# Kernel optimization log

Hardware: AMD Instinct MI355X
Metric: run time of the kernel (lower is better)

The kernel has to match this reference:

```python
"""Hybrid diffusion / flow-matching backbone: DEPTH layers over latent tokens with an un-noised context prefix.

Inputs:  x (BATCH, SEQ, D_MODEL) latent tokens on a row-major grid of width GRID_W,
         c (BATCH, D_MODEL) conditioning vector, ctx (BATCH, CTX_LEN, D_MODEL) context tokens,
         c_ctx (D_MODEL,) learned conditioning vector for context tokens, plus per-layer weights.
Output:  (BATCH, SEQ, D_MODEL) latent stream after DEPTH layers.

Each layer (same weights for context and latent tokens, adaLN modulation from SiLU(c) or SiLU(c_ctx)):
  1. macaron half-step SwiGLU FFN (residual weight 1/2, adaLN gate)
  2. parallel token mixers on one normalised input through ONE combined input projection:
       A: grouped-query attention, QK-RMSNorm, 2-D axial rotary (latent only), 128-query block sweep
       B: differential attention (two softmax maps, learned lambda, per-head RMSNorm, (1-lambda_init))
       C: Fourier mixing: real part of 2-D DFT over (positions, group channels) per channel group
     each branch -> D_MODEL, merged by per-channel sigmoid gates (one per branch), one output projection
  3. macaron half-step SwiGLU FFN
Latent queries attend in one softmax to all latent keys plus all context keys; context queries attend
only to context keys; the Fourier mixer treats context and latent as separate sequences.
"""
import math
import jax, jax.numpy as jnp
from jax import lax

D_MODEL = 1024
BATCH = 2
SEQ = 8192
DEPTH = 2

GRID_W = 64
CTX_LEN = 256
HEAD_DIM = 64
A_HEADS = 8
A_KV_HEADS = 2
A_GROUP = A_HEADS // A_KV_HEADS
B_HEADS = 4
B_V_DIM = 2 * HEAD_DIM
C_GROUPS = 4
C_GROUP_DIM = 128
N_BRANCH = 3
BRANCH_W = 512
A_Q_W = A_HEADS * HEAD_DIM
A_KV_W = A_KV_HEADS * HEAD_DIM
B_QK_W = B_HEADS * 2 * HEAD_DIM
B_V_W = B_HEADS * B_V_DIM
C_W = C_GROUPS * C_GROUP_DIM
GATE_W = N_BRANCH * D_MODEL
IN_W = A_Q_W + 2 * A_KV_W + 2 * B_QK_W + B_V_W + C_W + GATE_W
D_FF = ((8 * D_MODEL // 3 + 127) // 128) * 128
N_MOD = 9
Q_BLOCK = 128
ROPE_THETA = 10000.0
EPS = 1e-6


def rmsnorm(x, g):
    xf = x.astype(jnp.float32)
    y = xf * lax.rsqrt(jnp.mean(xf * xf, axis=-1, keepdims=True) + EPS)
    return (y * g.astype(jnp.float32)).astype(x.dtype)


def modulate(x, shift, scale):
    return x * (1 + scale[:, None, :]) + shift[:, None, :]


def swiglu(x, wi, wo):
    g, u = jnp.split(x @ wi, 2, axis=-1)
    return (jax.nn.silu(g) * u) @ wo


def ffn_half(h, m, k, g_norm, wi, wo):
    hn = modulate(rmsnorm(h, g_norm), m[3 * k], m[3 * k + 1])
    return h + 0.5 * m[3 * k + 2][:, None, :] * swiglu(hn, wi, wo)


def axial_rope(n_tok):
    rows = n_tok // GRID_W
    row = jnp.repeat(jnp.arange(rows, dtype=jnp.float32), GRID_W)
    col = jnp.tile(jnp.arange(GRID_W, dtype=jnp.float32), rows)
    n_freq = HEAD_DIM // 4
    inv = jnp.power(ROPE_THETA, -jnp.arange(n_freq, dtype=jnp.float32) / n_freq)
    ang = jnp.concatenate([row[:, None] * inv, col[:, None] * inv], axis=-1)
    return jnp.cos(ang), jnp.sin(ang)


def apply_rope(x, cos, sin):
    shp = (1, x.shape[1]) + (1,) * (x.ndim - 3) + (x.shape[-1] // 2,)
    cs = cos.reshape(shp).astype(x.dtype)
    sn = sin.reshape(shp).astype(x.dtype)
    x1, x2 = jnp.split(x, 2, axis=-1)
    return jnp.concatenate([x1 * cs - x2 * sn, x1 * sn + x2 * cs], axis=-1)


def split_projection(z):
    sizes = (A_Q_W, A_KV_W, A_KV_W, B_QK_W, B_QK_W, B_V_W, C_W)
    idx = []
    o = 0
    for s in sizes:
        o += s
        idx.append(o)
    return jnp.split(z, idx, axis=-1)


def project_tokens(hn, w_in, qk_g, cos, sin):
    bn, n = hn.shape[:2]
    qa, ka, va, qb, kb, vb, uc, gl = split_projection(hn @ w_in)
    qa = rmsnorm(qa.reshape(bn, n, A_KV_HEADS, A_GROUP, HEAD_DIM), qk_g[0])
    ka = rmsnorm(ka.reshape(bn, n, A_KV_HEADS, HEAD_DIM), qk_g[1])
    va = va.reshape(bn, n, A_KV_HEADS, HEAD_DIM)
    qb = rmsnorm(qb.reshape(bn, n, B_HEADS, 2, HEAD_DIM), qk_g[2])
    kb = rmsnorm(kb.reshape(bn, n, B_HEADS, 2, HEAD_DIM), qk_g[3])
    vb = vb.reshape(bn, n, B_HEADS, B_V_DIM)
    if cos is not None:
        qa = apply_rope(qa, cos, sin)
        ka = apply_rope(ka, cos, sin)
        qb = apply_rope(qb, cos, sin)
        kb = apply_rope(kb, cos, sin)
    uc = uc.reshape(bn, n, C_GROUPS, C_GROUP_DIM)
    return qa, ka, va, qb, kb, vb, uc, gl


def gqa_attend(q, k, v):
    s = jnp.einsum('bqhgd,bkhd->bhgqk', q.astype(jnp.float32) * HEAD_DIM ** -0.5, k.astype(jnp.float32))
    p = jax.nn.softmax(s, axis=-1)
    return jnp.einsum('bhgqk,bkhd->bqhgd', p.astype(v.dtype), v)


def diff_attend(q, k, v, lam):
    s = jnp.einsum('bqhmd,bkhmd->bhmqk', q.astype(jnp.float32) * HEAD_DIM ** -0.5, k.astype(jnp.float32))
    p = jax.nn.softmax(s, axis=-1)
    p = p[:, :, 0] - lam * p[:, :, 1]
    return jnp.einsum('bhqk,bkhe->bqhe', p.astype(v.dtype), v)


def sweep_query_blocks(fn, q):
    bn, s = q.shape[:2]
    nb = s // Q_BLOCK
    blocks = jnp.moveaxis(q.reshape((bn, nb, Q_BLOCK) + q.shape[2:]), 1, 0)
    out = jnp.moveaxis(lax.map(fn, blocks), 0, 1)
    return out.reshape((bn, s) + out.shape[3:])


def diff_lambda(lp, lam_init):
    lpf = lp.astype(jnp.float32)
    return jnp.exp(jnp.sum(lpf[0] * lpf[1])) - jnp.exp(jnp.sum(lpf[2] * lpf[3])) + lam_init


def fourier_mix(u):
    f = jnp.fft.fft2(u.astype(jnp.float32), axes=(1, 3), norm='ortho')
    return jnp.real(f).astype(u.dtype)


def merge_branches(ya, yb, yc, gl, w_branch, w_out):
    bn, n = ya.shape[:2]
    br = jnp.stack([ya.reshape(bn, n, BRANCH_W), yb.reshape(bn, n, BRANCH_W), yc.reshape(bn, n, BRANCH_W)], axis=2)
    proj = jnp.einsum('bnie,ied->bnid', br, w_branch)
    gates = jax.nn.sigmoid(gl.reshape(bn, n, N_BRANCH, D_MODEL))
    return jnp.sum(gates * proj, axis=2) @ w_out


def setup_inputs(seed: int = 0) -> dict:
    key = jax.random.key(seed)
    ks = jax.random.split(key, 16)
    f32 = jnp.float32
    d = D_MODEL
    x = jax.random.normal(ks[0], (BATCH, SEQ, d), f32)
    c = jax.random.normal(ks[1], (BATCH, d), f32)
    ctx = jax.random.normal(ks[2], (BATCH, CTX_LEN, d), f32)
    c_ctx = jax.random.normal(ks[3], (d,), f32)
    w_ada = jax.random.normal(ks[4], (DEPTH, d, N_MOD * d), f32) * (0.5 * d ** -0.5)
    b_ada = jax.random.normal(ks[5], (DEPTH, N_MOD * d), f32) * 0.02
    norm_g = 1.0 + 0.05 * jax.random.normal(ks[6], (DEPTH, 3, d), f32)
    ffn_wi = jax.random.normal(ks[7], (DEPTH, 2, d, 2 * D_FF), f32) * d ** -0.5
    ffn_wo = jax.random.normal(ks[8], (DEPTH, 2, D_FF, d), f32) * D_FF ** -0.5
    w_in = jax.random.normal(ks[9], (DEPTH, d, IN_W), f32) * d ** -0.5
    qk_g = 1.0 + 0.05 * jax.random.normal(ks[10], (DEPTH, 4, HEAD_DIM), f32)
    diff_lam = 0.1 * jax.random.normal(ks[11], (DEPTH, 4, HEAD_DIM), f32)
    diff_subln_g = 1.0 + 0.05 * jax.random.normal(ks[12], (DEPTH, B_V_DIM), f32)
    w_branch = jax.random.normal(ks[13], (DEPTH, N_BRANCH, BRANCH_W, d), f32) * BRANCH_W ** -0.5
    w_out = jax.random.normal(ks[14], (DEPTH, d, d), f32) * d ** -0.5
    return {"x": x, "c": c, "ctx": ctx, "c_ctx": c_ctx, "w_ada": w_ada, "b_ada": b_ada,
            "norm_g": norm_g, "ffn_wi": ffn_wi, "ffn_wo": ffn_wo, "w_in": w_in, "qk_g": qk_g,
            "diff_lam": diff_lam, "diff_subln_g": diff_subln_g, "w_branch": w_branch, "w_out": w_out}


def reference(x, c, ctx, c_ctx, w_ada, b_ada, norm_g, ffn_wi, ffn_wo, w_in, qk_g,
              diff_lam, diff_subln_g, w_branch, w_out):
    cos, sin = axial_rope(x.shape[1])
    h, hc = x, ctx
    for l in range(DEPTH):
        last = l == DEPTH - 1
        ml = jnp.split(jax.nn.silu(c) @ w_ada[l] + b_ada[l], N_MOD, axis=-1)
        mc = jnp.split(jax.nn.silu(c_ctx)[None] @ w_ada[l] + b_ada[l], N_MOD, axis=-1)

        h = ffn_half(h, ml, 0, norm_g[l, 0], ffn_wi[l, 0], ffn_wo[l, 0])
        hc = ffn_half(hc, mc, 0, norm_g[l, 0], ffn_wi[l, 0], ffn_wo[l, 0])

        hn = modulate(rmsnorm(h, norm_g[l, 1]), ml[3], ml[4])
        hcn = modulate(rmsnorm(hc, norm_g[l, 1]), mc[3], mc[4])
        qa, ka, va, qb, kb, vb, uc, gl = project_tokens(hn, w_in[l], qk_g[l], cos, sin)
        qa_c, ka_c, va_c, qb_c, kb_c, vb_c, uc_c, gl_c = project_tokens(hcn, w_in[l], qk_g[l], None, None)
        lam_init = 0.8 - 0.6 * math.exp(-0.3 * l)
        lam = diff_lambda(diff_lam[l], lam_init)

        ka_all = jnp.concatenate([ka_c, ka], axis=1)
        va_all = jnp.concatenate([va_c, va], axis=1)
        kb_all = jnp.concatenate([kb_c, kb], axis=1)
        vb_all = jnp.concatenate([vb_c, vb], axis=1)
        ya = sweep_query_blocks(lambda qblk: gqa_attend(qblk, ka_all, va_all), qa)
        yb = sweep_query_blocks(lambda qblk: diff_attend(qblk, kb_all, vb_all, lam), qb)
        yb = rmsnorm(yb, diff_subln_g[l]) * (1.0 - lam_init)
        yc = fourier_mix(uc)
        h = h + ml[5][:, None, :] * merge_branches(ya, yb, yc, gl, w_branch[l], w_out[l])

        if not last:
            ya_c = gqa_attend(qa_c, ka_c, va_c)
            yb_c = rmsnorm(diff_attend(qb_c, kb_c, vb_c, lam), diff_subln_g[l]) * (1.0 - lam_init)
            yc_c = fourier_mix(uc_c)
            hc = hc + mc[5][:, None, :] * merge_branches(ya_c, yb_c, yc_c, gl_c, w_branch[l], w_out[l])

        h = ffn_half(h, ml, 2, norm_g[l, 2], ffn_wi[l, 1], ffn_wo[l, 1])
        if not last:
            hc = ffn_half(hc, mc, 2, norm_g[l, 2], ffn_wi[l, 1], ffn_wo[l, 1])
    return h
```

## Files before the change

kernel.hip:

```cpp
#include <hip/hip_runtime.h>
#include <hip/hip_cooperative_groups.h>
#include <hip/hip_bf16.h>
#include <cstdio>
#include <cstdint>
#include <cmath>
namespace cg = cooperative_groups;

#define LAS __attribute__((address_space(3)))
constexpr int LDS_BYTES = 147456, MISC_OFF = 131072 + 320, WTAB_OFF = MISC_OFF + 128;
__device__ __forceinline__ int lane_id() { int l; asm volatile("v_mbcnt_lo_u32_b32 %0, -1, 0\n\tv_mbcnt_hi_u32_b32 %0, -1, %0" : "=&v"(l)); return l; }
__device__ __forceinline__ unsigned hw_slot() { return (unsigned)__builtin_amdgcn_s_getreg((5 << 11) | 4) & 63u; }
__device__ __forceinline__ int my_tid() {
    extern __shared__ __attribute__((aligned(16))) unsigned char lds_raw[];
    const int w = ((volatile LAS int*)((LAS unsigned char*)lds_raw + WTAB_OFF))[hw_slot()];
    return __builtin_amdgcn_readfirstlane(w) * 64 + lane_id();
}

namespace pg8 {
#define PG8_LAS __attribute__((address_space(3)))
typedef unsigned short bf16_t;
typedef short bf16x8 __attribute__((ext_vector_type(8)));
typedef float f32x4 __attribute__((ext_vector_type(4)));
typedef unsigned u32x4 __attribute__((ext_vector_type(4)));
constexpr int BM = 256, BK = 64, HALF = 128, HTB = HALF * BK * 2  , STAGE_BYTES = 8 * HTB, NXCD = 8, WGM = 8;
// ... 339 lines not shown
    #pragma unroll
    for(int r=0;r<16;++r){const int orow=crow(r,hi);
      #pragma unroll
      for(int d0=0;d0<2;++d0)stg[orow*64+d0*32+r32]=__float2bfloat16(o[d0][r]*rli[r]);}
    asm volatile("s_waitcnt lgkmcnt(0)":::"memory");
    #pragma unroll
    for(int i=0;i<4;++i){const int row=i*8+(lane>>3),ch=lane&7; const u32x4 v=*(const u32x4*)(stg+row*64+ch*8); ATTN_STORE16(Ow+(long)row*ldo+ch*8,v);} }
  asm volatile("s_waitcnt lgkmcnt(0)\n\ts_barrier":::"memory");
  #undef DMA_K
  #undef DMA_V
  #undef CMASK
  #undef START
  #undef RESC
  #undef ROT
}
constexpr int ATTN_LDS_BYTES=LDS_BYTES;
#undef SBAR
#undef WAIT_BAR
}


constexpr int NWAVES = 8;
constexpr int DMODEL = 1024, NBATCH = 2, SEQL = 8192, CTXL = 256, RPB = SEQL + CTXL, MROWS = NBATCH * RPB, NLAYER = 2;
constexpr int DFF = 2816, NUP = 2 * DFF, INW = 5888, ZW = 5376, NMODV = 9, MODW = NMODV * DMODEL;
constexpr int ZQA = 0, ZKA = 512, ZVA = 640, ZQB = 768, ZKB = 1280, ZVB = 1792, ZGATE = 2304;
constexpr int TPB = RPB / 256;
constexpr float EPSN = 1e-6f;
constexpr int HN = 4096;

constexpr size_t MiB = 1u << 20, KiB = 1024;
// ... 329 lines not shown
        for (int q = 0; q < 4; ++q) { red[(slice * 3 + 0) * 64 + c4 * 4 + q] = a0[q]; red[(slice * 3 + 1) * 64 + c4 * 4 + q] = a1[q]; red[(slice * 3 + 2) * 64 + c4 * 4 + q] = a2[q]; }
        __syncthreads();
        if (F.tid < 192) { const int set = F.tid >> 6, col = F.tid & 63; float s = 0.f;
            for (int sl = 0; sl < 32; ++sl) s += red[(sl * 3 + set) * 64 + col];
            WSP(float, WS_MOD)[((size_t)l * 3 + set) * MODW + cb * 64 + col] = s + F.b_ada[(size_t)l * MODW + cb * 64 + col]; }
        __syncthreads();
    }
}
__device__ __forceinline__ const float* hrow_ptr(const float* lat, const float* ctxp, int row, int& set) {
    const int b = row / RPB, w = row % RPB;
    if (w < CTXL) { set = 2; return ctxp + ((size_t)b * CTXL + w) * 1024; }
    set = b; return lat + ((size_t)b * SEQL + (w - CTXL)) * 1024;
}
__device__ __forceinline__ void norm_mod(Frame& F, const float* lat, const float* ctxp, const float* g, const float* modl  , int ishift, float* copy_ctx, const float* parts, int nparts) {
    const int gw = F.bid * NWAVES + F.wave, NGW = F.G * NWAVES;
    for (int row = gw; row < MROWS; row += NGW) {
        int set; const float* hr = hrow_ptr(lat, ctxp, row, set);
        const float* sh = modl + (size_t)set * MODW + ishift * 1024; const float* sc = sh + 1024;
        f32x4 v[4]; float ss = 0.f;
#pragma unroll
        for (int j = 0; j < 4; ++j) v[j] = *((const f32x4*)hr + F.lane + 64 * j);
        if (set == 2 && parts != nullptr) { const float* pr = parts + (hr - ctxp);
            for (int p = 0; p < nparts; ++p) {
#pragma unroll
                for (int j = 0; j < 4; ++j) v[j] += *((const f32x4*)(pr + (size_t)p * 512 * 1024) + F.lane + 64 * j); } }
#pragma unroll
        for (int j = 0; j < 4; ++j) ss += (v[j][0] * v[j][0] + v[j][1] * v[j][1]) + (v[j][2] * v[j][2] + v[j][3] * v[j][3]);
        const float rstd = 1.0f / sqrtf(wave_sum(ss) * (1.0f / 1024.0f) + EPSN);
        if (copy_ctx != nullptr && set == 2) { f32x4* cp = (f32x4*)(copy_ctx + (hr - ctxp)) + F.lane;
#pragma unroll
            for (int j = 0; j < 4; ++j) cp[64 * j] = v[j]; }
        unsigned long long* o8 = (unsigned long long*)(WSP(bf16, WS_HN) + (size_t)row * 1024) + F.lane;
#pragma unroll
        for (int j = 0; j < 4; ++j) { const f32x4 gg = *((const f32x4*)g + F.lane + 64 * j), s1 = *((const f32x4*)sc + F.lane + 64 * j), s0 = *((const f32x4*)sh + F.lane + 64 * j);
            const f32x4 y = v[j] * rstd * gg * (s1 + 1.0f) + s0;
            o8[64 * j] = (unsigned long long)pk2(y[0], y[1]) | ((unsigned long long)pk2(y[2], y[3]) << 32); }
    }
}
__device__ __forceinline__ void make_rope(Frame& F) {
    const int t0 = F.bid * 512 + F.tid, NT_ = F.G * 512;
    float* ct = WSP(float, WS_ROPE); float* st = ct + SEQL * 32;
    for (int it = t0; it < SEQL * 32; it += NT_) { const int s = it >> 5, i = it & 31;
        const float inv = exp2f(-(float)(i & 15) * (13.287712379549449f / 16.0f));
        const float pos = (float)((i < 16) ? (s >> 6) : (s & 63)); float sn, cs; sincosf(pos * inv, &sn, &cs); ct[it] = cs; st[it] = sn; }
}
__device__ __forceinline__ void qk_rope(Frame& F, int l) {
    const int gw = F.bid * NWAVES + F.wave, NGW = F.G * NWAVES;
    const float* qg = F.qk_g + (size_t)l * 256;
    const float* ct = WSP(float, WS_ROPE); const float* st = ct + SEQL * 32;
    for (int row = gw; row < MROWS; row += NGW) {
        const int w = row % RPB; bf16* zr = WSP(bf16, WS_Z) + (size_t)row * ZW;
#pragma unroll
        for (int pass = 0; pass < 2; ++pass) {
            const int q = pass * 64 + F.lane; const bool act = q < 104; const int hv = act ? (q >> 2) : 0, c = q & 3;
            int col, gsel; bool isq;
            if (hv < 8) { col = ZQA + hv * 64; gsel = 0; isq = true; } else if (hv < 10) { col = ZKA + (hv - 8) * 64; gsel = 1; isq = false; }
            else if (hv < 18) { col = ZQB + (hv - 10) * 64; gsel = 2; isq = true; } else { col = ZKB + (hv - 18) * 64; gsel = 3; isq = false; }
            const v4u lo = *(const v4u*)(zr + col + 8 * c), hi = *(const v4u*)(zr + col + 32 + 8 * c);
            float x1[8], x2[8];
            x1[0] = bflo(lo.x); x1[1] = bfhi(lo.x); x1[2] = bflo(lo.y); x1[3] = bfhi(lo.y); x1[4] = bflo(lo.z); x1[5] = bfhi(lo.z); x1[6] = bflo(lo.w); x1[7] = bfhi(lo.w);
            x2[0] = bflo(hi.x); x2[1] = bfhi(hi.x); x2[2] = bflo(hi.y); x2[3] = bfhi(hi.y); x2[4] = bflo(hi.z); x2[5] = bfhi(hi.z); x2[6] = bflo(hi.w); x2[7] = bfhi(hi.w);
            float ss = 0.f;
#pragma unroll
            for (int e = 0; e < 8; ++e) ss += x1[e] * x1[e] + x2[e] * x2[e];
            ss += shfl_xor(ss, 1); ss += shfl_xor(ss, 2);
            const float rstd = 1.0f / sqrtf(ss * (1.0f / 64.0f) + EPSN);
            const float sc = isq ? attn_body::C2 : 1.0f;
            const f32x4 ga = *(const f32x4*)(qg + gsel * 64 + 8 * c), gb = *(const f32x4*)(qg + gsel * 64 + 8 * c + 4), gc = *(const f32x4*)(qg + gsel * 64 + 32 + 8 * c), gd = *(const f32x4*)(qg + gsel * 64 + 36 + 8 * c);
            f32x4 ca = {1.f, 1.f, 1.f, 1.f}, cb = ca, sa = {0.f, 0.f, 0.f, 0.f}, sb = sa;
            if (w >= CTXL) { const int s = w - CTXL; ca = *(const f32x4*)(ct + s * 32 + 8 * c); cb = *(const f32x4*)(ct + s * 32 + 8 * c + 4); sa = *(const f32x4*)(st + s * 32 + 8 * c); sb = *(const f32x4*)(st + s * 32 + 8 * c + 4); }
            float o1[8], o2[8];
#pragma unroll
            for (int e = 0; e < 8; ++e) { const float g1 = e < 4 ? ga[e & 3] : gb[e & 3], g2 = e < 4 ? gc[e & 3] : gd[e & 3], cs = e < 4 ? ca[e & 3] : cb[e & 3], sn = e < 4 ? sa[e & 3] : sb[e & 3];
                const float y1 = x1[e] * rstd * g1, y2 = x2[e] * rstd * g2; o1[e] = (y1 * cs - y2 * sn) * sc; o2[e] = (y1 * sn + y2 * cs) * sc; }
            if (act) { v4u a, b2; a.x = pk2(o1[0], o1[1]); a.y = pk2(o1[2], o1[3]); a.z = pk2(o1[4], o1[5]); a.w = pk2(o1[6], o1[7]);
                b2.x = pk2(o2[0], o2[1]); b2.y = pk2(o2[2], o2[3]); b2.z = pk2(o2[4], o2[5]); b2.w = pk2(o2[6], o2[7]);
                *(v4u*)(zr + col + 8 * c) = a; *(v4u*)(zr + col + 32 + 8 * c) = b2; }
        }
    }
}
__device__ __forceinline__ void make_pq(Frame& F) {
    const int t0 = F.bid * 512 + F.tid, NT_ = F.G * 512;
    const bf16* T1 = WSP(bf16, WS_T1T); bf16* PQ = WSP(bf16, WS_PQ);
    for (int it = t0; it < 2 * 512 * HN; it += NT_) {
        const int n = it & (HN - 1), col = (it >> 12) & 511, b = it >> 21;
        const bf16* xr = T1 + (size_t)col * MROWS + b * RPB + CTXL;
        const int nm = (HN - n) & (HN - 1);
        const float x0 = bf2f(xr[n]), x1 = bf2f(xr[n + HN]), y0 = bf2f(xr[nm]), y1 = bf2f(xr[nm + HN]);
        float sn, co, snm, com; sincospif((float)n * (1.0f / HN), &sn, &co); sincospif((float)nm * (1.0f / HN), &snm, &com);
        const float p = x0 + x1, q = (x0 - x1) * co + (y0 - y1) * snm;
        PQ[((size_t)(b * 2 + 0) * 512 + col) * HN + n] = (bf16)(pk2(p, 0.f) & 0xffffu);
        PQ[((size_t)(b * 2 + 1) * 512 + col) * HN + n] = (bf16)(pk2(q, 0.f) & 0xffffu);
    }
}
__device__ __forceinline__ void post_mix(Frame& F, int l) {
    const int gw = F.bid * NWAVES + F.wave, NGW = F.G * NWAVES;
    const float lam_init = 0.8f - 0.6f * expf(-0.3f * (float)l);
    const float* dl = F.diff_lam + (size_t)l * 256;
    const float s1 = wave_sum(dl[F.lane] * dl[64 + F.lane]), s2 = wave_sum(dl[128 + F.lane] * dl[192 + F.lane]);
    const float lam = expf(s1) - expf(s2) + lam_init;
    const float* sg = F.subln_g + (size_t)l * 128 + (F.lane & 15) * 8;
    float gsc[8];
#pragma unroll
    for (int e = 0; e < 8; ++e) gsc[e] = sg[e] * (1.0f - lam_init);
    const bf16* OB = WSP(bf16, WS_HN); const bf16* T2 = WSP(bf16, WS_T2); bf16* Z = WSP(bf16, WS_Z);
    for (int row = gw; row < MROWS; row += NGW) {
        const int b = row / RPB, w = row % RPB;
// ... 28 lines not shown
                mm_[0] += bflo(mv.x); mm_[1] += bfhi(mv.x); mm_[2] += bflo(mv.y); mm_[3] += bfhi(mv.y); mm_[4] += bflo(mv.z); mm_[5] += bfhi(mv.z); mm_[6] += bflo(mv.w); mm_[7] += bfhi(mv.w); }
            v4u o; o.x = pk2((r[0] + mm_[0]) * sc, (r[1] + mm_[1]) * sc); o.y = pk2((r[2] + mm_[2]) * sc, (r[3] + mm_[3]) * sc);
            o.z = pk2((r[4] + mm_[4]) * sc, (r[5] + mm_[5]) * sc); o.w = pk2((r[6] + mm_[6]) * sc, (r[7] + mm_[7]) * sc);
            *(v4u*)(Z + (size_t)row * ZW + ZKB + F.lane * 8) = o;
        }
    }
}
__device__ __forceinline__ void hartley_ctx(Frame& F) {
    for (int r = F.bid; r < 4; r += F.G) { const int b = r >> 1;
        pg8::Gemm g{WSP(bf16, WS_CAS256), WSP(bf16, WS_T1T) + (size_t)b * RPB, 256, 512, 256, 256, MROWS};
        pg8::OneUnit S{0, r & 1};
        pg8::EpiStore E{WSP(bf16, WS_T2), 512, 1 << 30, b * RPB, 1};
        pg8::gemm_phase<pg8::EpiStore, pg8::OneUnit, true, true, 256, 256, MROWS>(F.lds, g, S, E); }
}
__device__ __forceinline__ void mixer_phase(Frame& F, int l) {
    constexpr int NAL = NBATCH * 24 * 32, NHL = 256, NAC = NBATCH * 24;
    const int TOTAL = (l == NLAYER - 1) ? NAL + NHL : NAL + NHL + NAC;
    unsigned* qctr = F.ctl + CW_Q + 64 * l;
    bf16* Z = WSP(bf16, WS_Z);
    for (;;) {
        if (F.tid == 0) F.MISC[0] = __hip_atomic_fetch_add(qctr, 1u, __ATOMIC_RELAXED, __HIP_MEMORY_SCOPE_AGENT);
        __syncthreads();
        const int it = (int)F.MISC[0];
        __syncthreads();
        if (it >= TOTAL) break;
        if (it >= NAL && it < NAL + NHL) {
            int r = it - NAL; const int kh = r & 1; r >>= 1; const int b = r >> 6, r6 = r & 63, par = r6 >> 5, r2 = r6 & 31;
            pg8::Gemm g{WSP(bf16, WS_CAS) + kh * (HN / 2), WSP(bf16, WS_PQ) + (size_t)(b * 2 + par) * 512 * HN + kh * (HN / 2), HN, 512, HN / 2, HN, HN};
            pg8::OneUnit S{r2 >> 1, r2 & 1};
            pg8::EpiStore E{WSP(bf16, kh ? WS_T2B : WS_T2), 512, 1 << 30, b * RPB + CTXL + par, 2};
            pg8::gemm_phase<pg8::EpiStore, pg8::OneUnit, true, true, HN / 2, HN, HN>(F.lds, g, S, E);
        } else {
            int r = it, b, hu, qrow, nt;
            if (r < NAL) { const int qb = r & 31; r >>= 5; hu = r % 24; b = r / 24; qrow = b * RPB + CTXL + qb * 256; nt = RPB / 64; }
            else { r -= NAL + NHL; hu = r % 24; b = r / 24; qrow = b * RPB; nt = CTXL / 64; }
            const bf16 *Qp, *Kp, *Vp; bf16* Op; int po;
            if (hu < 8) { Qp = Z + ZQA + hu * 64; Kp = Z + ZKA + (hu >> 2) * 64; Vp = Z + ZVA + (hu >> 2) * 64; Op = Z + ZQA + hu * 64; po = ZW; }
            else { const int j = hu - 8, h = j >> 2, mm = (j >> 1) & 1, vh = j & 1; Qp = Z + ZQB + (h * 2 + mm) * 64; Kp = Z + ZKB + (h * 2 + mm) * 64; Vp = Z + ZVB + h * 128 + vh * 64;
                   Op = WSP(bf16, WS_HN) + mm * 512 + h * 128 + vh * 64; po = 1024; }
            const size_t kv0 = (size_t)b * RPB;
            attn_body::attn_unit<8>((const attn_body::bf16*)(Qp + (size_t)qrow * ZW), ZW, (const attn_body::bf16*)(Kp + kv0 * ZW), ZW, (const attn_body::bf16*)(Vp + kv0 * ZW), ZW,
                                    (attn_body::bf16*)(Op + (size_t)qrow * po), po, nt, (char*)F.lds);
        }
    }
}

#ifndef MK_PER_PHASE
#define MK_PER_PHASE 0
#endif
constexpr int NPHASE = 1 + 13 * NLAYER;
struct Args { const float* in[15]; float* out; unsigned char* ws; int ph_lo, ph_hi; };
__device__ __forceinline__ void load_frame(Frame& F) {
    const __attribute__((address_space(4))) Args* a = (const __attribute__((address_space(4))) Args*)__builtin_amdgcn_kernarg_segment_ptr();
    asm volatile("" : "+s"(a));
    extern __shared__ __attribute__((aligned(16))) unsigned char lds_raw[];
    F.lds = (LAS unsigned char*)lds_raw; F.MISC = (volatile LAS unsigned*)(F.lds + MISC_OFF);
    int t = my_tid(); asm volatile("" : "+v"(t));
// ... 118 lines not shown
```

Before: 4.617 ms.

## Fuse differential-attention V halves into one 128-wide unit; batch rows in norm/rope/PQ loops

New measurement: 4.151 ms. 10.1% less time.

```diff
diff --git a/kernel.hip b/kernel.hip
--- a/kernel.hip
+++ b/kernel.hip
@@ -377,6 +377,153 @@
   #undef RESC
   #undef ROT
 }
+constexpr int LDS_WS128=LDS_V+NSLOT*16384, LDS_OST128=LDS_WS128+NW*64*4, LDS_BYTES128=LDS_OST128+NW*4096;
+template<int THRL> __device__ __forceinline__ void attn_unit128(const bf16*Q0,int ldq,const bf16*__restrict__ Kh,int ldk,const bf16*__restrict__ Vh,int ldv,bf16*O0,int ldo,int NT,char*shm){
+  int tid_=my_tid(); asm volatile("":"+v"(tid_)); const int tid=tid_,lane=tid&63,r32=lane&31,hi=lane>>5; const int wid=__builtin_amdgcn_readfirstlane(tid>>6);
+  const bf16*Qw=Q0+(long)(wid*QBLK)*ldq;
+  const unsigned lds0=(unsigned)(uintptr_t)shm;
+  float*wsf=(float*)(shm+LDS_WS128)+wid*64;
+  const bf16*ksrc=Kh+(long)lane*ldk+wid*8;
+  const bf16*vsrc=Vh+(long)(16*(wid&3)+(lane>>2))*ldv+(wid>>2)*32+(lane&3)*8;
+  const unsigned kdst=lds0+LDS_K+wid*1024, vdst=lds0+LDS_V+wid*1024;
+  #define DMA_K(t,slot) glds16(ksrc+(long)(t)*KVBLK*ldk,(unsigned)__builtin_amdgcn_readfirstlane(kdst+(slot)))
+  #define DMA_V(t,slot) do{ glds16(vsrc+(long)(t)*KVBLK*ldv,(unsigned)__builtin_amdgcn_readfirstlane(vdst+2*(slot))); glds16(vsrc+(long)(t)*KVBLK*ldv+64,(unsigned)__builtin_amdgcn_readfirstlane(vdst+2*(slot)+8192)); }while(0)
+  const int vb0=(int)(lds0+LDS_V)+((lane>>4)&1)*32+(lane&3)*8+(4*hi+((lane&15)>>2))*64;
+  const char*Kbase=shm+LDS_K; bf16x8 kf[8];
+  const lds_cptr shm3=(lds_cptr)shm; const lds_cptr kp0=shm3+LDS_K+hi*1024+r32*16; const lds_cptr vp0=shm3+LDS_V+((lane>>4)&1)*32+(lane&3)*8+(4*hi+((lane&15)>>2))*64;
+  DMA_K(0,0);DMA_V(0,0);DMA_K(1,SLOTB);
+  bf16x8 qr[4];
+  #pragma unroll
+  for(int d0=0;d0<4;++d0)qr[d0]=*reinterpret_cast<const bf16x8*>(&Qw[(long)r32*ldq+d0*16+hi*8]);
+  float mhat=0.f,l_reg=0.f;f32x16 o[4];o[0]=f32x16{};o[1]=f32x16{};o[2]=f32x16{};o[3]=f32x16{};f32x16 negm=f32x16{};asm volatile("":"+v"(negm));
+  #define CMASK(P0,P1,t) do{}while(0)
+  bool resc=false;
+  #define START(P0,P1) do{ const float rm=rowmax(P0,P1); resc=false; \
+    { const float dl=rm; mhat=fadd_s(mhat,dl); \
+      _Pragma("unroll") for(int r=0;r<16;++r){P0[r]=fsub_s(P0[r],dl);P1[r]=fsub_s(P1[r],dl);} \
+      _Pragma("unroll") for(int r=0;r<16;++r)negm[r]=-mhat; asm volatile("":"+v"(negm)); } \
+    _Pragma("unroll") for(int r=0;r<16;++r)P0[r]=__builtin_amdgcn_exp2f(P0[r]); }while(0)
+  #define RESC() do{ if(resc){ asm volatile("s_waitcnt lgkmcnt(0)":::"memory"); \
+      _Pragma("unroll") for(int d_=0;d_<4;++d_) _Pragma("unroll") for(int r=0;r<16;++r)o[d_][r]*=wsf[crow(r,hi)]; } }while(0)
+  f32x16 pA0,pA1,pB0,pB1;
+  int sl_prev=0,sl_cur=0,sl_next=SLOTB;
+  #define ROT() do{sl_prev=sl_cur;sl_cur=sl_next;sl_next=(sl_next==(NSLOT-1)*SLOTB)?0:sl_next+SLOTB;}while(0)
+  DMA_K(2,2*SLOTB);
+  WAIT_BAR(3);
+  qkt(pA0,pA1,Kbase,qr,negm,r32,hi);asm volatile("s_nop 15\n\ts_nop 7":"+v"(pA0),"+v"(pA1));CMASK(pA0,pA1,0);
+  START(pA0,pA1);
+  _Pragma("unroll") for(int r=0;r<16;++r)pA1[r]=__builtin_amdgcn_exp2f(pA1[r]);
+  WAIT_BAR(0);
+  DMA_K(3,0);DMA_V(1,SLOTB);
+  ROT();
+  kload8(kf,kp0+sl_cur);
+  WAIT_BAR(3);
+  s16x4 vlo[8],vhi[8]; u32x4 pw0,pw1,pw2,pw3;
+  #define PKW(P,B) cvtpk_s(P[B],P[B+1])
+  #define PAF(k) __builtin_bit_cast(bf16x8,pw##k)
+  #define VFR(i) (bf16x8){vlo[i][0],vlo[i][1],vlo[i][2],vlo[i][3],vhi[i][0],vhi[i][1],vhi[i][2],vhi[i][3]}
+  #define PIN(x) asm volatile("":"+v"(x))
+  #define MX3(a,b,c) __builtin_fmaxf(__builtin_fmaxf((a),(b)),(c))
+  #define GAPA(MF,A0,A1,A2,A3,W0,W1,PW) do{ MF; sacc+=A0; sacc+=A1; sacc+=A2; sacc+=A3; PIN(sacc); W0; W1; PIN(PW); SBAR(); }while(0)
+  #define EX(v) __builtin_amdgcn_exp2f(v)
+  #define GAPB(MF,X,B) do{ MF; X[B]=EX(X[B]); X[B+1]=EX(X[B+1]); X[B+2]=EX(X[B+2]); X[B+3]=EX(X[B+3]); PIN(X); SBAR(); }while(0)
+  #define VRD(i) do{ vlo[i]=vtr(vp_+(((i)>>2)*4096+((i)&3)*1024)); vhi[i]=vtr(vp_+(((i)>>2)*4096+((i)&3)*1024+512)); }while(0)
+  #define VRDQ(i) do{ vlo[i]=vtr(vq_+(((i)>>2)*4096+((i)&3)*1024)); vhi[i]=vtr(vq_+(((i)>>2)*4096+((i)&3)*1024+512)); }while(0)
+  #define KRD(G,j) do{ if(G){ kload2(kf,kp0+sl_next,j); SBAR(); } }while(0)
+  #define STEP(C0,C1,P0,P1,t,GK,GV,GL) do{ SBAR(); \
+    const lds_cptr vp_=vp0+2*sl_prev; \
+    VRD(0); SBAR(); float sacc=(P0[0]+P0[1]); \
+    GAPA(C0=__builtin_amdgcn_mfma_f32_32x32x16_bf16(kf[0],qr[0],negm,0,0,0), P0[2],P0[3],P0[4],P0[5],     pw0[0]=PKW(P0,0), pw0[1]=PKW(P0,2), pw0); \
+    VRD(4); SBAR(); GAPA(C1=__builtin_amdgcn_mfma_f32_32x32x16_bf16(kf[1],qr[0],negm,0,0,0), P0[6],P0[7],P0[8],P0[9],     pw0[2]=PKW(P0,4), pw0[3]=PKW(P0,6), pw0); \
+    VRD(1); SBAR(); GAPA(C0=__builtin_amdgcn_mfma_f32_32x32x16_bf16(kf[2],qr[1],C0,0,0,0),   P0[10],P0[11],P0[12],P0[13], pw1[0]=PKW(P0,8), pw1[1]=PKW(P0,10), pw1); \
+    VRD(5); SBAR(); GAPA(C1=__builtin_amdgcn_mfma_f32_32x32x16_bf16(kf[3],qr[1],C1,0,0,0),   P0[14],P0[15],P1[0],P1[1],   pw1[2]=PKW(P0,12),pw1[3]=PKW(P0,14), pw1); \
+    VRD(2); SBAR(); GAPA(C0=__builtin_amdgcn_mfma_f32_32x32x16_bf16(kf[4],qr[2],C0,0,0,0),   P1[2],P1[3],P1[4],P1[5],     pw2[0]=PKW(P1,0), pw2[1]=PKW(P1,2), pw2); \
+    VRD(6); SBAR(); GAPA(C1=__builtin_amdgcn_mfma_f32_32x32x16_bf16(kf[5],qr[2],C1,0,0,0),   P1[6],P1[7],P1[8],P1[9],     pw2[2]=PKW(P1,4), pw2[3]=PKW(P1,6), pw2); \
+    VRD(3); SBAR(); GAPA(C0=__builtin_amdgcn_mfma_f32_32x32x16_bf16(kf[6],qr[3],C0,0,0,0),   P1[10],P1[11],P1[12],P1[13], pw3[0]=PKW(P1,8), pw3[1]=PKW(P1,10), pw3); \
+    VRD(7); SBAR(); GAPA(C1=__builtin_amdgcn_mfma_f32_32x32x16_bf16(kf[7],qr[3],C1,0,0,0),   P1[14],P1[15],0.f,0.f,       pw3[2]=PKW(P1,12),pw3[3]=PKW(P1,14), pw3); \
+    l_reg+=sacc; \
+    if(GK){DMA_K((t)+3,sl_cur);} if(GV){DMA_V((t)+1,sl_next);} \
+    CMASK(C0,C1,t); \
+    { float a=MX3(C0[0],C0[1],C1[0]),b=MX3(C0[2],C0[3],C1[1]); a=MX3(a,C1[2],C1[3]); \
+      _Pragma("unroll") for(int r=4;r<16;r+=4){a=MX3(a,C0[r],C0[r+1]);b=MX3(b,C0[r+2],C0[r+3]);a=MX3(a,C1[r],C1[r+1]);b=MX3(b,C1[r+2],C1[r+3]);} \
+      float rm=__builtin_fmaxf(a,b); { auto rr=__builtin_amdgcn_permlane32_swap(__float_as_uint(rm),__float_as_uint(rm),false,false); rm=__builtin_fmaxf(__uint_as_float(rr[0]),__uint_as_float(rr[1])); } \
+      resc=false; \
+      if(__builtin_expect(__any(rm>(float)THRL),0)){ const float dl=__builtin_fmaxf(rm,0.f); mhat+=dl; \
+        _Pragma("unroll") for(int r=0;r<16;++r){C0[r]-=dl;C1[r]-=dl;} \
+        _Pragma("unroll") for(int r=0;r<16;++r)negm[r]=-mhat; asm volatile("":"+v"(negm)); \
+        const float f=__builtin_amdgcn_exp2f(-dl); l_reg*=f; if(hi==0)wsf[r32]=f; resc=true; } } \
+    SBAR(); \
+    GAPB(o[0]=__builtin_amdgcn_mfma_f32_32x32x16_bf16(PAF(0),VFR(0),o[0],0,0,0), C0,0); \
+    GAPB(o[1]=__builtin_amdgcn_mfma_f32_32x32x16_bf16(PAF(0),VFR(4),o[1],0,0,0), C0,4); \
+    KRD(GL,0); GAPB(o[0]=__builtin_amdgcn_mfma_f32_32x32x16_bf16(PAF(1),VFR(1),o[0],0,0,0), C0,8); \
+    KRD(GL,1); GAPB(o[1]=__builtin_amdgcn_mfma_f32_32x32x16_bf16(PAF(1),VFR(5),o[1],0,0,0), C0,12); \
+    KRD(GL,2); GAPB(o[0]=__builtin_amdgcn_mfma_f32_32x32x16_bf16(PAF(2),VFR(2),o[0],0,0,0), C1,0); \
+    KRD(GL,3); GAPB(o[1]=__builtin_amdgcn_mfma_f32_32x32x16_bf16(PAF(2),VFR(6),o[1],0,0,0), C1,4); \
+    GAPB(o[0]=__builtin_amdgcn_mfma_f32_32x32x16_bf16(PAF(3),VFR(3),o[0],0,0,0), C1,8); \
+    GAPB(o[1]=__builtin_amdgcn_mfma_f32_32x32x16_bf16(PAF(3),VFR(7),o[1],0,0,0), C1,12); \
+    { const lds_cptr vq_=vp_+8192; VRDQ(0);VRDQ(4);VRDQ(1);VRDQ(5);VRDQ(2);VRDQ(6);VRDQ(3);VRDQ(7); asm volatile("s_waitcnt lgkmcnt(0)":::"memory"); SBAR(); \
+      o[2]=__builtin_amdgcn_mfma_f32_32x32x16_bf16(PAF(0),VFR(0),o[2],0,0,0); o[3]=__builtin_amdgcn_mfma_f32_32x32x16_bf16(PAF(0),VFR(4),o[3],0,0,0); \
+      o[2]=__builtin_amdgcn_mfma_f32_32x32x16_bf16(PAF(1),VFR(1),o[2],0,0,0); o[3]=__builtin_amdgcn_mfma_f32_32x32x16_bf16(PAF(1),VFR(5),o[3],0,0,0); \
+      o[2]=__builtin_amdgcn_mfma_f32_32x32x16_bf16(PAF(2),VFR(2),o[2],0,0,0); o[3]=__builtin_amdgcn_mfma_f32_32x32x16_bf16(PAF(2),VFR(6),o[3],0,0,0); \
+      o[2]=__builtin_amdgcn_mfma_f32_32x32x16_bf16(PAF(3),VFR(3),o[2],0,0,0); o[3]=__builtin_amdgcn_mfma_f32_32x32x16_bf16(PAF(3),VFR(7),o[3],0,0,0); \
+      SBAR(); } \
+    }while(0)
+  int t=1;
+  #undef CMASK
+  #define CMASK(P0,P1,t) do{}while(0)
+  for(;t+5<NT;t+=2){
+    STEP(pB0,pB1,pA0,pA1,t,true,true,true);     WAIT_BAR(3); RESC(); ROT();
+    STEP(pA0,pA1,pB0,pB1,t+1,true,true,true);   WAIT_BAR(3); RESC(); ROT();
+  }
+  #undef CMASK
+  #define CMASK(P0,P1,t) do{}while(0)
+  #define ENDW(tt) do{ if((tt)+3<NT){WAIT_BAR(3);} else if((tt)+2<NT){WAIT_BAR(2);} else {WAIT_BAR(0);} }while(0)
+  for(;t+1<NT;t+=2){
+    STEP(pB0,pB1,pA0,pA1,t,(t+3<NT),(t+1<NT),(t+1<NT));       ENDW(t);   RESC(); ROT();
+    STEP(pA0,pA1,pB0,pB1,t+1,(t+4<NT),(t+2<NT),(t+2<NT));     ENDW(t+1); RESC(); ROT();
+  }
+  STEP(pB0,pB1,pA0,pA1,NT-1,false,false,false); RESC();
+  { float sacc=pB0[0]+pB0[1]; _Pragma("unroll") for(int r=2;r<16;++r)sacc+=pB0[r]; _Pragma("unroll") for(int r=0;r<16;++r)sacc+=pB1[r]; l_reg+=sacc;
+    pw0=(u32x4){PKW(pB0,0),PKW(pB0,2),PKW(pB0,4),PKW(pB0,6)};pw1=(u32x4){PKW(pB0,8),PKW(pB0,10),PKW(pB0,12),PKW(pB0,14)};pw2=(u32x4){PKW(pB1,0),PKW(pB1,2),PKW(pB1,4),PKW(pB1,6)};pw3=(u32x4){PKW(pB1,8),PKW(pB1,10),PKW(pB1,12),PKW(pB1,14)};
+    SBAR(); pv(o,vb0+2*sl_cur,PAF(0),PAF(1),PAF(2),PAF(3)); pv(o+2,vb0+2*sl_cur+8192,PAF(0),PAF(1),PAF(2),PAF(3)); }
+  #undef PKW
+  #undef PAF
+  #undef VFR
+  #undef PIN
+  #undef MX3
+  #undef GAPA
+  #undef GAPB
+  #undef EX
+  #undef VRD
+  #undef KRD
+  #undef VRDQ
+  #undef STEP
+  #undef ENDW
+  {auto rr=__builtin_amdgcn_permlane32_swap(__float_as_uint(l_reg),__float_as_uint(l_reg),false,false);l_reg=__uint_as_float(rr[0])+__uint_as_float(rr[1]);}
+  if(hi==0)wsf[32+r32]=l_reg;asm volatile("s_waitcnt lgkmcnt(0)":::"memory");
+  float rli[16];
+  #pragma unroll
+  for(int r=0;r<16;++r)rli[r]=__builtin_amdgcn_rcpf(wsf[32+crow(r,hi)]);
+  bf16*Ow=O0+(long)(wid*QBLK)*ldo;
+  { bf16*stg=(bf16*)(shm+LDS_OST128)+wid*2048;
+    #pragma unroll
+    for(int h2=0;h2<2;++h2){
+      #pragma unroll
+      for(int r=0;r<16;++r){const int orow=crow(r,hi);
+        #pragma unroll
+        for(int d0=0;d0<2;++d0)stg[orow*64+d0*32+r32]=__float2bfloat16(o[2*h2+d0][r]*rli[r]);}
+      asm volatile("s_waitcnt lgkmcnt(0)":::"memory");
+      #pragma unroll
+      for(int i=0;i<4;++i){const int row=i*8+(lane>>3),ch=lane&7; const u32x4 v=*(const u32x4*)(stg+row*64+ch*8); ATTN_STORE16(Ow+(long)row*ldo+h2*64+ch*8,v);}
+      asm volatile("s_waitcnt lgkmcnt(0)":::"memory"); } }
+  asm volatile("s_waitcnt lgkmcnt(0)\n\ts_barrier":::"memory");
+  #undef DMA_K
+  #undef DMA_V
+  #undef CMASK
+  #undef START
+  #undef RESC
+  #undef ROT
+}
 constexpr int ATTN_LDS_BYTES=LDS_BYTES;
 #undef SBAR
 #undef WAIT_BAR
@@ -736,27 +883,41 @@
 }
 __device__ __forceinline__ void norm_mod(Frame& F, const float* lat, const float* ctxp, const float* g, const float* modl  , int ishift, float* copy_ctx, const float* parts, int nparts) {
     const int gw = F.bid * NWAVES + F.wave, NGW = F.G * NWAVES;
-    for (int row = gw; row < MROWS; row += NGW) {
-        int set; const float* hr = hrow_ptr(lat, ctxp, row, set);
-        const float* sh = modl + (size_t)set * MODW + ishift * 1024; const float* sc = sh + 1024;
-        f32x4 v[4]; float ss = 0.f;
-#pragma unroll
-        for (int j = 0; j < 4; ++j) v[j] = *((const f32x4*)hr + F.lane + 64 * j);
-        if (set == 2 && parts != nullptr) { const float* pr = parts + (hr - ctxp);
-            for (int p = 0; p < nparts; ++p) {
-#pragma unroll
-                for (int j = 0; j < 4; ++j) v[j] += *((const f32x4*)(pr + (size_t)p * 512 * 1024) + F.lane + 64 * j); } }
-#pragma unroll
-        for (int j = 0; j < 4; ++j) ss += (v[j][0] * v[j][0] + v[j][1] * v[j][1]) + (v[j][2] * v[j][2] + v[j][3] * v[j][3]);
-        const float rstd = 1.0f / sqrtf(wave_sum(ss) * (1.0f / 1024.0f) + EPSN);
-        if (copy_ctx != nullptr && set == 2) { f32x4* cp = (f32x4*)(copy_ctx + (hr - ctxp)) + F.lane;
-#pragma unroll
-            for (int j = 0; j < 4; ++j) cp[64 * j] = v[j]; }
-        unsigned long long* o8 = (unsigned long long*)(WSP(bf16, WS_HN) + (size_t)row * 1024) + F.lane;
-#pragma unroll
-        for (int j = 0; j < 4; ++j) { const f32x4 gg = *((const f32x4*)g + F.lane + 64 * j), s1 = *((const f32x4*)sc + F.lane + 64 * j), s0 = *((const f32x4*)sh + F.lane + 64 * j);
-            const f32x4 y = v[j] * rstd * gg * (s1 + 1.0f) + s0;
-            o8[64 * j] = (unsigned long long)pk2(y[0], y[1]) | ((unsigned long long)pk2(y[2], y[3]) << 32); }
+    constexpr int NR = 3;
+    for (int row0 = gw; row0 < MROWS; row0 += NR * NGW) {
+        f32x4 v[NR][4]; int set[NR]; const float* hr[NR]; bool ok[NR]; float ss[NR];
+#pragma unroll
+        for (int r = 0; r < NR; ++r) { const int row = row0 + r * NGW; ok[r] = row < MROWS; hr[r] = hrow_ptr(lat, ctxp, ok[r] ? row : gw, set[r]);
+#pragma unroll
+            for (int j = 0; j < 4; ++j) v[r][j] = *((const f32x4*)hr[r] + F.lane + 64 * j); }
+#pragma unroll
+        for (int r = 0; r < NR; ++r) {
+            if (set[r] == 2 && parts != nullptr) { const float* pr = parts + (hr[r] - ctxp);
+                for (int p = 0; p < nparts; ++p) {
+#pragma unroll
+                    for (int j = 0; j < 4; ++j) v[r][j] += *((const f32x4*)(pr + (size_t)p * 512 * 1024) + F.lane + 64 * j); } }
+            float s = 0.f;
+#pragma unroll
+            for (int j = 0; j < 4; ++j) s += (v[r][j][0] * v[r][j][0] + v[r][j][1] * v[r][j][1]) + (v[r][j][2] * v[r][j][2] + v[r][j][3] * v[r][j][3]);
+            ss[r] = s; }
+#pragma unroll
+        for (int o = 1; o < 64; o <<= 1) {
+#pragma unroll
+            for (int r = 0; r < NR; ++r) ss[r] += shfl_xor(ss[r], o); }
+#pragma unroll
+        for (int r = 0; r < NR; ++r) if (ok[r]) {
+            const int row = row0 + r * NGW;
+            const float rstd = 1.0f / sqrtf(ss[r] * (1.0f / 1024.0f) + EPSN);
+            const float* sh = modl + (size_t)set[r] * MODW + ishift * 1024; const float* sc = sh + 1024;
+            if (copy_ctx != nullptr && set[r] == 2) { f32x4* cp = (f32x4*)(copy_ctx + (hr[r] - ctxp)) + F.lane;
+#pragma unroll
+                for (int j = 0; j < 4; ++j) cp[64 * j] = v[r][j]; }
+            unsigned long long* o8 = (unsigned long long*)(WSP(bf16, WS_HN) + (size_t)row * 1024) + F.lane;
+#pragma unroll
+            for (int j = 0; j < 4; ++j) { const f32x4 gg = *((const f32x4*)g + F.lane + 64 * j), s1 = *((const f32x4*)sc + F.lane + 64 * j), s0 = *((const f32x4*)sh + F.lane + 64 * j);
+                const f32x4 y = v[r][j] * rstd * gg * (s1 + 1.0f) + s0;
+                o8[64 * j] = (unsigned long long)pk2(y[0], y[1]) | ((unsigned long long)pk2(y[2], y[3]) << 32); }
+        }
     }
 }
 __device__ __forceinline__ void make_rope(Frame& F) {
@@ -770,49 +931,63 @@
     const int gw = F.bid * NWAVES + F.wave, NGW = F.G * NWAVES;
     const float* qg = F.qk_g + (size_t)l * 256;
     const float* ct = WSP(float, WS_ROPE); const float* st = ct + SEQL * 32;
-    for (int row = gw; row < MROWS; row += NGW) {
-        const int w = row % RPB; bf16* zr = WSP(bf16, WS_Z) + (size_t)row * ZW;
-#pragma unroll
-        for (int pass = 0; pass < 2; ++pass) {
-            const int q = pass * 64 + F.lane; const bool act = q < 104; const int hv = act ? (q >> 2) : 0, c = q & 3;
-            int col, gsel; bool isq;
-            if (hv < 8) { col = ZQA + hv * 64; gsel = 0; isq = true; } else if (hv < 10) { col = ZKA + (hv - 8) * 64; gsel = 1; isq = false; }
-            else if (hv < 18) { col = ZQB + (hv - 10) * 64; gsel = 2; isq = true; } else { col = ZKB + (hv - 18) * 64; gsel = 3; isq = false; }
-            const v4u lo = *(const v4u*)(zr + col + 8 * c), hi = *(const v4u*)(zr + col + 32 + 8 * c);
-            float x1[8], x2[8];
-            x1[0] = bflo(lo.x); x1[1] = bfhi(lo.x); x1[2] = bflo(lo.y); x1[3] = bfhi(lo.y); x1[4] = bflo(lo.z); x1[5] = bfhi(lo.z); x1[6] = bflo(lo.w); x1[7] = bfhi(lo.w);
-            x2[0] = bflo(hi.x); x2[1] = bfhi(hi.x); x2[2] = bflo(hi.y); x2[3] = bfhi(hi.y); x2[4] = bflo(hi.z); x2[5] = bfhi(hi.z); x2[6] = bflo(hi.w); x2[7] = bfhi(hi.w);
-            float ss = 0.f;
-#pragma unroll
-            for (int e = 0; e < 8; ++e) ss += x1[e] * x1[e] + x2[e] * x2[e];
-            ss += shfl_xor(ss, 1); ss += shfl_xor(ss, 2);
-            const float rstd = 1.0f / sqrtf(ss * (1.0f / 64.0f) + EPSN);
-            const float sc = isq ? attn_body::C2 : 1.0f;
-            const f32x4 ga = *(const f32x4*)(qg + gsel * 64 + 8 * c), gb = *(const f32x4*)(qg + gsel * 64 + 8 * c + 4), gc = *(const f32x4*)(qg + gsel * 64 + 32 + 8 * c), gd = *(const f32x4*)(qg + gsel * 64 + 36 + 8 * c);
-            f32x4 ca = {1.f, 1.f, 1.f, 1.f}, cb = ca, sa = {0.f, 0.f, 0.f, 0.f}, sb = sa;
-            if (w >= CTXL) { const int s = w - CTXL; ca = *(const f32x4*)(ct + s * 32 + 8 * c); cb = *(const f32x4*)(ct + s * 32 + 8 * c + 4); sa = *(const f32x4*)(st + s * 32 + 8 * c); sb = *(const f32x4*)(st + s * 32 + 8 * c + 4); }
-            float o1[8], o2[8];
-#pragma unroll
-            for (int e = 0; e < 8; ++e) { const float g1 = e < 4 ? ga[e & 3] : gb[e & 3], g2 = e < 4 ? gc[e & 3] : gd[e & 3], cs = e < 4 ? ca[e & 3] : cb[e & 3], sn = e < 4 ? sa[e & 3] : sb[e & 3];
-                const float y1 = x1[e] * rstd * g1, y2 = x2[e] * rstd * g2; o1[e] = (y1 * cs - y2 * sn) * sc; o2[e] = (y1 * sn + y2 * cs) * sc; }
-            if (act) { v4u a, b2; a.x = pk2(o1[0], o1[1]); a.y = pk2(o1[2], o1[3]); a.z = pk2(o1[4], o1[5]); a.w = pk2(o1[6], o1[7]);
-                b2.x = pk2(o2[0], o2[1]); b2.y = pk2(o2[2], o2[3]); b2.z = pk2(o2[4], o2[5]); b2.w = pk2(o2[6], o2[7]);
-                *(v4u*)(zr + col + 8 * c) = a; *(v4u*)(zr + col + 32 + 8 * c) = b2; }
+    const int c = F.lane & 3;
+    int col[2], gsel[2]; bool isq[2], act[2];
+#pragma unroll
+    for (int pass = 0; pass < 2; ++pass) { const int q = pass * 64 + F.lane; act[pass] = q < 104; const int hv = act[pass] ? (q >> 2) : 0;
+        if (hv < 8) { col[pass] = ZQA + hv * 64; gsel[pass] = 0; isq[pass] = true; } else if (hv < 10) { col[pass] = ZKA + (hv - 8) * 64; gsel[pass] = 1; isq[pass] = false; }
+        else if (hv < 18) { col[pass] = ZQB + (hv - 10) * 64; gsel[pass] = 2; isq[pass] = true; } else { col[pass] = ZKB + (hv - 18) * 64; gsel[pass] = 3; isq[pass] = false; } }
+    for (int row0 = gw; row0 < MROWS; row0 += 2 * NGW) {
+        v4u lo[2][2], hi[2][2];
+#pragma unroll
+        for (int rr = 0; rr < 2; ++rr) { const int row = row0 + rr * NGW; const bf16* zr = WSP(bf16, WS_Z) + (size_t)(row < MROWS ? row : gw) * ZW;
+#pragma unroll
+            for (int pass = 0; pass < 2; ++pass) { lo[rr][pass] = *(const v4u*)(zr + col[pass] + 8 * c); hi[rr][pass] = *(const v4u*)(zr + col[pass] + 32 + 8 * c); } }
+#pragma unroll
+        for (int rr = 0; rr < 2; ++rr) { const int row = row0 + rr * NGW; const bool ok = row < MROWS; const int w = (ok ? row : gw) % RPB; bf16* zr = WSP(bf16, WS_Z) + (size_t)(ok ? row : gw) * ZW;
+#pragma unroll
+            for (int pass = 0; pass < 2; ++pass) {
+                const v4u lo_ = lo[rr][pass], hi_ = hi[rr][pass];
+                float x1[8], x2[8];
+                x1[0] = bflo(lo_.x); x1[1] = bfhi(lo_.x); x1[2] = bflo(lo_.y); x1[3] = bfhi(lo_.y); x1[4] = bflo(lo_.z); x1[5] = bfhi(lo_.z); x1[6] = bflo(lo_.w); x1[7] = bfhi(lo_.w);
+                x2[0] = bflo(hi_.x); x2[1] = bfhi(hi_.x); x2[2] = bflo(hi_.y); x2[3] = bfhi(hi_.y); x2[4] = bflo(hi_.z); x2[5] = bfhi(hi_.z); x2[6] = bflo(hi_.w); x2[7] = bfhi(hi_.w);
+                float ss = 0.f;
+#pragma unroll
+                for (int e = 0; e < 8; ++e) ss += x1[e] * x1[e] + x2[e] * x2[e];
+                ss += shfl_xor(ss, 1); ss += shfl_xor(ss, 2);
+                const float rstd = 1.0f / sqrtf(ss * (1.0f / 64.0f) + EPSN);
+                const float sc = isq[pass] ? attn_body::C2 : 1.0f;
+                const float* gq = qg + gsel[pass] * 64 + 8 * c;
+                const f32x4 ga = *(const f32x4*)(gq), gb = *(const f32x4*)(gq + 4), gc = *(const f32x4*)(gq + 32), gd = *(const f32x4*)(gq + 36);
+                f32x4 ca = {1.f, 1.f, 1.f, 1.f}, cb = ca, sa = {0.f, 0.f, 0.f, 0.f}, sb = sa;
+                if (w >= CTXL) { const int s = w - CTXL; ca = *(const f32x4*)(ct + s * 32 + 8 * c); cb = *(const f32x4*)(ct + s * 32 + 8 * c + 4); sa = *(const f32x4*)(st + s * 32 + 8 * c); sb = *(const f32x4*)(st + s * 32 + 8 * c + 4); }
+                float o1[8], o2[8];
+#pragma unroll
+                for (int e = 0; e < 8; ++e) { const float g1 = e < 4 ? ga[e & 3] : gb[e & 3], g2 = e < 4 ? gc[e & 3] : gd[e & 3], cs = e < 4 ? ca[e & 3] : cb[e & 3], sn = e < 4 ? sa[e & 3] : sb[e & 3];
+                    const float y1 = x1[e] * rstd * g1, y2 = x2[e] * rstd * g2; o1[e] = (y1 * cs - y2 * sn) * sc; o2[e] = (y1 * sn + y2 * cs) * sc; }
+                if (act[pass] && ok) { v4u a, b2; a.x = pk2(o1[0], o1[1]); a.y = pk2(o1[2], o1[3]); a.z = pk2(o1[4], o1[5]); a.w = pk2(o1[6], o1[7]);
+                    b2.x = pk2(o2[0], o2[1]); b2.y = pk2(o2[2], o2[3]); b2.z = pk2(o2[4], o2[5]); b2.w = pk2(o2[6], o2[7]);
+                    *(v4u*)(zr + col[pass] + 8 * c) = a; *(v4u*)(zr + col[pass] + 32 + 8 * c) = b2; }
+            }
         }
     }
 }
 __device__ __forceinline__ void make_pq(Frame& F) {
     const int t0 = F.bid * 512 + F.tid, NT_ = F.G * 512;
     const bf16* T1 = WSP(bf16, WS_T1T); bf16* PQ = WSP(bf16, WS_PQ);
-    for (int it = t0; it < 2 * 512 * HN; it += NT_) {
-        const int n = it & (HN - 1), col = (it >> 12) & 511, b = it >> 21;
-        const bf16* xr = T1 + (size_t)col * MROWS + b * RPB + CTXL;
-        const int nm = (HN - n) & (HN - 1);
-        const float x0 = bf2f(xr[n]), x1 = bf2f(xr[n + HN]), y0 = bf2f(xr[nm]), y1 = bf2f(xr[nm + HN]);
-        float sn, co, snm, com; sincospif((float)n * (1.0f / HN), &sn, &co); sincospif((float)nm * (1.0f / HN), &snm, &com);
-        const float p = x0 + x1, q = (x0 - x1) * co + (y0 - y1) * snm;
-        PQ[((size_t)(b * 2 + 0) * 512 + col) * HN + n] = (bf16)(pk2(p, 0.f) & 0xffffu);
-        PQ[((size_t)(b * 2 + 1) * 512 + col) * HN + n] = (bf16)(pk2(q, 0.f) & 0xffffu);
+    for (int it0 = t0; it0 < 2 * 512 * HN; it0 += 4 * NT_) {
+        float x0[4], x1[4], y0[4], y1[4];
+#pragma unroll
+        for (int u = 0; u < 4; ++u) { const int it = it0 + u * NT_; const int itc = it < 2 * 512 * HN ? it : t0;
+            const int n = itc & (HN - 1), col = (itc >> 12) & 511, b = itc >> 21; const bf16* xr = T1 + (size_t)col * MROWS + b * RPB + CTXL; const int nm = (HN - n) & (HN - 1);
+            x0[u] = bf2f(xr[n]); x1[u] = bf2f(xr[n + HN]); y0[u] = bf2f(xr[nm]); y1[u] = bf2f(xr[nm + HN]); }
+#pragma unroll
+        for (int u = 0; u < 4; ++u) { const int it = it0 + u * NT_; if (it < 2 * 512 * HN) {
+            const int n = it & (HN - 1), col = (it >> 12) & 511, b = it >> 21; const int nm = (HN - n) & (HN - 1);
+            float sn, co, snm, com; sincospif((float)n * (1.0f / HN), &sn, &co); sincospif((float)nm * (1.0f / HN), &snm, &com);
+            const float p = x0[u] + x1[u], q = (x0[u] - x1[u]) * co + (y0[u] - y1[u]) * snm;
+            PQ[((size_t)(b * 2 + 0) * 512 + col) * HN + n] = (bf16)(pk2(p, 0.f) & 0xffffu);
+            PQ[((size_t)(b * 2 + 1) * 512 + col) * HN + n] = (bf16)(pk2(q, 0.f) & 0xffffu); } }
     }
 }
 __device__ __forceinline__ void post_mix(Frame& F, int l) {
@@ -871,7 +1046,7 @@
         pg8::gemm_phase<pg8::EpiStore, pg8::OneUnit, true, true, 256, 256, MROWS>(F.lds, g, S, E); }
 }
 __device__ __forceinline__ void mixer_phase(Frame& F, int l) {
-    constexpr int NAL = NBATCH * 24 * 32, NHL = 256, NAC = NBATCH * 24;
+    constexpr int NAL = NBATCH * 16 * 32, NHL = 256, NAC = NBATCH * 16;
     const int TOTAL = (l == NLAYER - 1) ? NAL + NHL : NAL + NHL + NAC;
     unsigned* qctr = F.ctl + CW_Q + 64 * l;
     bf16* Z = WSP(bf16, WS_Z);
@@ -888,16 +1063,19 @@
             pg8::EpiStore E{WSP(bf16, kh ? WS_T2B : WS_T2), 512, 1 << 30, b * RPB + CTXL + par, 2};
             pg8::gemm_phase<pg8::EpiStore, pg8::OneUnit, true, true, HN / 2, HN, HN>(F.lds, g, S, E);
         } else {
-            int r = it, b, hu, qrow, nt;
-            if (r < NAL) { const int qb = r & 31; r >>= 5; hu = r % 24; b = r / 24; qrow = b * RPB + CTXL + qb * 256; nt = RPB / 64; }
-            else { r -= NAL + NHL; hu = r % 24; b = r / 24; qrow = b * RPB; nt = CTXL / 64; }
-            const bf16 *Qp, *Kp, *Vp; bf16* Op; int po;
-            if (hu < 8) { Qp = Z + ZQA + hu * 64; Kp = Z + ZKA + (hu >> 2) * 64; Vp = Z + ZVA + (hu >> 2) * 64; Op = Z + ZQA + hu * 64; po = ZW; }
-            else { const int j = hu - 8, h = j >> 2, mm = (j >> 1) & 1, vh = j & 1; Qp = Z + ZQB + (h * 2 + mm) * 64; Kp = Z + ZKB + (h * 2 + mm) * 64; Vp = Z + ZVB + h * 128 + vh * 64;
-                   Op = WSP(bf16, WS_HN) + mm * 512 + h * 128 + vh * 64; po = 1024; }
+            int b, j, qrow, nt; bool big;
+            if (it < NAL) { const int r = it & 511; big = it < 512; const int qb = r & 31; j = (r >> 5) & 7; b = r >> 8; qrow = b * RPB + CTXL + qb * 256; nt = RPB / 64; }
+            else { const int r = it - NAL - NHL; big = r < 16; j = r & 7; b = (r >> 3) & 1; qrow = b * RPB; nt = CTXL / 64; }
             const size_t kv0 = (size_t)b * RPB;
-            attn_body::attn_unit<8>((const attn_body::bf16*)(Qp + (size_t)qrow * ZW), ZW, (const attn_body::bf16*)(Kp + kv0 * ZW), ZW, (const attn_body::bf16*)(Vp + kv0 * ZW), ZW,
-                                    (attn_body::bf16*)(Op + (size_t)qrow * po), po, nt, (char*)F.lds);
+            if (big) { const int h = j >> 1, mm = j & 1;
+                const bf16* Qp = Z + ZQB + (h * 2 + mm) * 64; const bf16* Kp = Z + ZKB + (h * 2 + mm) * 64; const bf16* Vp = Z + ZVB + h * 128; bf16* Op = WSP(bf16, WS_HN) + mm * 512 + h * 128;
+                attn_body::attn_unit128<8>((const attn_body::bf16*)(Qp + (size_t)qrow * ZW), ZW, (const attn_body::bf16*)(Kp + kv0 * ZW), ZW, (const attn_body::bf16*)(Vp + kv0 * ZW), ZW,
+                                           (attn_body::bf16*)(Op + (size_t)qrow * 1024), 1024, nt, (char*)F.lds);
+            } else {
+                const bf16* Qp = Z + ZQA + j * 64; const bf16* Kp = Z + ZKA + (j >> 2) * 64; const bf16* Vp = Z + ZVA + (j >> 2) * 64; bf16* Op = Z + ZQA + j * 64;
+                attn_body::attn_unit<8>((const attn_body::bf16*)(Qp + (size_t)qrow * ZW), ZW, (const attn_body::bf16*)(Kp + kv0 * ZW), ZW, (const attn_body::bf16*)(Vp + kv0 * ZW), ZW,
+                                        (attn_body::bf16*)(Op + (size_t)qrow * ZW), ZW, nt, (char*)F.lds);
+            }
         }
     }
 }
```
